# Kernel optimization log

Measured on AMD Instinct MI355X. Metric: run time of the kernel, lower is better.

## Reference

```python
"""Hybrid bidirectional encoder layer (parallel gated branches + product-key expert retrieval).

Inputs:
  x_prompt (BATCH, SEQ, D_MODEL), x_sample (DEC_BATCH, DEC_SEQ, D_MODEL), plus per-layer weights
  with a leading DEPTH axis (shared by both request groups).
Outputs:
  (y_prompt (BATCH, SEQ, D_MODEL), y_sample (DEC_BATCH, DEC_SEQ, D_MODEL)).

Per layer:
  h = RMSNorm(x); one combined projection h @ w_in -> [q | k | v | glu_a | glu_b | gates]
  branch A: Conformer conv module (GLU -> centred depthwise conv(31) -> LayerNorm -> swish -> pointwise to D_MODEL)
  branch B: dilated sliding-window attention, 3 head groups with (window, dilation) = (128,1),(512,4),(2048,16),
            partial rotary on the first quarter of each head dim; groups combined per head slot by softmax-denominator weights,
            then projected to D_MODEL
  merged = sigmoid(gate_B) * attn + sigmoid(gate_A) * conv; x = x + merged @ w_out
  x = x + PEER(RMSNorm(x))
Final RMSNorm.
"""
import jax, jax.numpy as jnp
from jax import lax
import numpy as np

D_MODEL = 1024
BATCH = 8
SEQ = 8192
DEPTH = 1
DEC_BATCH = 16
DEC_SEQ = 4096

HEAD_DIM = 64
N_GROUPS = 3
HEADS_PER_GROUP = 4
ATTN_WIDTH = N_GROUPS * HEADS_PER_GROUP * HEAD_DIM
ATTN_OUT_WIDTH = HEADS_PER_GROUP * HEAD_DIM
WINDOWS = (128, 512, 2048)
DILATIONS = (1, 4, 16)
ROT_DIM = HEAD_DIM // 4
ROPE_THETA = 500000.0
Q_BLOCK = 128
NEG_INF = -1e30
CONV_WIDTH = 512
CONV_KERNEL = 31
N_BRANCHES = 2
IN_COLS = 3 * ATTN_WIDTH + 2 * CONV_WIDTH + N_BRANCHES * D_MODEL
PEER_HEADS = 8
N_SUBKEYS = 128
N_EXPERTS = N_SUBKEYS * N_SUBKEYS
PEER_KEY_DIM = 256
PEER_TOPK = 16
TOKEN_BLOCK = 128
EPS = 1e-6


def rms_norm(x, g):
    xf = x.astype(jnp.float32)
    y = xf * lax.rsqrt(jnp.mean(xf * xf, axis=-1, keepdims=True) + EPS)
    return (y * g.astype(jnp.float32)).astype(x.dtype)


def partial_rotary(x, pos):
    half = ROT_DIM // 2
    inv = ROPE_THETA ** (-jnp.arange(half, dtype=jnp.float32) * 2.0 / ROT_DIM)
    ang = pos.astype(jnp.float32)[:, None] * inv[None, :]
    cos = jnp.cos(ang)[None, :, None, None, :]
    sin = jnp.sin(ang)[None, :, None, None, :]
    xf = x.astype(jnp.float32)
    x1 = xf[..., :half]
    x2 = xf[..., half:ROT_DIM]
    out = jnp.concatenate([x1 * cos - x2 * sin, x1 * sin + x2 * cos, xf[..., ROT_DIM:]], axis=-1)
    return out.astype(x.dtype)


def dilation_offsets():
    return np.stack([d * np.arange(-(w // (2 * d)), w // (2 * d) + 1)
                     for w, d in zip(WINDOWS, DILATIONS)]).astype(np.int32)


def dilated_attention(q, k, v):
    B, S = q.shape[0], q.shape[1]
    offs = jnp.asarray(dilation_offsets())
    scale = HEAD_DIM ** -0.5
    gather = jax.vmap(lambda t, ix: jnp.take(t, ix, axis=1), in_axes=(2, 0), out_axes=2)

    def block(i):
        start = i * Q_BLOCK
        pos = start + jnp.arange(Q_BLOCK, dtype=jnp.int32)
        idx = pos[None, :, None] + offs[:, None, :]
        valid = (idx >= 0) & (idx < S)
        idxc = jnp.clip(idx, 0, S - 1)
        qb = lax.dynamic_slice_in_dim(q, start, Q_BLOCK, axis=1)
        kb = gather(k, idxc)
        vb = gather(v, idxc)
        s = jnp.einsum('bqghd,bqgjhd->bqghj', qb, kb).astype(jnp.float32) * scale
        mask = jnp.transpose(valid, (1, 0, 2))[None, :, :, None, :]
        s = jnp.where(mask, s, NEG_INF)
        m = jnp.max(s, axis=-1, keepdims=True)
        p = jnp.exp(s - m)
        den = jnp.sum(p, axis=-1)
        o = jnp.einsum('bqghj,bqgjhd->bqghd', p.astype(vb.dtype), vb).astype(jnp.float32) / den[..., None]
        lse = m[..., 0] + jnp.log(den)
        w = jax.nn.softmax(lse, axis=2)
        out = jnp.sum(w[..., None] * o, axis=2)
        return out.astype(q.dtype)

    out = lax.map(block, jnp.arange(S // Q_BLOCK))
    return jnp.transpose(out, (1, 0, 2, 3, 4)).reshape(B, S, ATTN_OUT_WIDTH)


def conv_module(a, b, dw_w, dw_b, ln_g, ln_b, pw_w, pw_b):
    u = a * jax.nn.sigmoid(b)
    u = lax.conv_general_dilated(
        u, dw_w[:, None, :].astype(u.dtype), window_strides=(1,),
        padding=[(CONV_KERNEL // 2, CONV_KERNEL // 2)],
        dimension_numbers=('NWC', 'WIO', 'NWC'),
        feature_group_count=CONV_WIDTH) + dw_b
    uf = u.astype(jnp.float32)
    mu = jnp.mean(uf, axis=-1, keepdims=True)
    var = jnp.mean(jnp.square(uf - mu), axis=-1, keepdims=True)
    un = ((uf - mu) * lax.rsqrt(var + EPS) * ln_g.astype(jnp.float32) + ln_b.astype(jnp.float32)).astype(u.dtype)
    return jax.nn.silu(un) @ pw_w + pw_b


def peer(x, wq, keys, u, v):
    shape = x.shape
    t = x.reshape(-1, D_MODEL)
    n_blocks = t.shape[0] // TOKEN_BLOCK

    def block(xb):
        q = (xb @ wq).reshape(TOKEN_BLOCK, PEER_HEADS, 2, PEER_KEY_DIM // 2)
        s = jnp.einsum('thcd,hckd->thck', q, keys).astype(jnp.float32)
        s_top, i_top = lax.top_k(s, PEER_TOPK)
        cand = (s_top[:, :, 0, :, None] + s_top[:, :, 1, None, :]).reshape(TOKEN_BLOCK, PEER_HEADS, PEER_TOPK * PEER_TOPK)
        cand_id = (i_top[:, :, 0, :, None] * N_SUBKEYS + i_top[:, :, 1, None, :]).reshape(TOKEN_BLOCK, PEER_HEADS, PEER_TOPK * PEER_TOPK)
        best, sel = lax.top_k(cand, PEER_TOPK)
        ids = jnp.take_along_axis(cand_id, sel, axis=-1)
        g = jax.nn.softmax(best, axis=-1)
        u_sel = u[ids]
        v_sel = v[ids]
        act = jax.nn.gelu(jnp.einsum('td,thkd->thk', xb, u_sel).astype(jnp.float32), approximate=False)
        return jnp.einsum('thk,thkd->td', (g * act).astype(xb.dtype), v_sel)

    out = lax.map(block, t.reshape(n_blocks, TOKEN_BLOCK, D_MODEL))
    return out.reshape(shape)


def encoder_layer(x, norm1_g, w_in, b_gate, w_attn_up, conv_dw_w, conv_dw_b, conv_ln_g, conv_ln_b,
                  conv_pw_w, conv_pw_b, w_out, norm2_g, peer_wq, peer_keys, peer_u, peer_v):
    B, S, _ = x.shape
    h = rms_norm(x, norm1_g)
    proj = h @ w_in
    cuts = np.cumsum([ATTN_WIDTH, ATTN_WIDTH, ATTN_WIDTH, CONV_WIDTH, CONV_WIDTH]).tolist()
    q, k, vv, glu_a, glu_b, gates = jnp.split(proj, cuts, axis=-1)
    hs = (B, S, N_GROUPS, HEADS_PER_GROUP, HEAD_DIM)
    pos = jnp.arange(S, dtype=jnp.int32)
    q = partial_rotary(q.reshape(hs), pos)
    k = partial_rotary(k.reshape(hs), pos)
    attn = dilated_attention(q, k, vv.reshape(hs)) @ w_attn_up
    conv = conv_module(glu_a, glu_b, conv_dw_w, conv_dw_b, conv_ln_g, conv_ln_b, conv_pw_w, conv_pw_b)
    g = jax.nn.sigmoid((gates + b_gate).astype(jnp.float32)).astype(x.dtype).reshape(B, S, N_BRANCHES, D_MODEL)
    mixed = g[:, :, 0, :] * attn + g[:, :, 1, :] * conv
    x = x + mixed @ w_out
    x = x + peer(rms_norm(x, norm2_g), peer_wq, peer_keys, peer_u, peer_v)
    return x


def setup_inputs(seed: int = 0) -> dict:
    key = jax.random.key(seed)
    ks = jax.random.split(key, 20)
    f32 = jnp.float32
    nrm = lambda k, shape, s: jax.random.normal(k, shape, f32) * s
    L = DEPTH
    return {
        "x_prompt": nrm(ks[0], (BATCH, SEQ, D_MODEL), 1.0),
        "x_sample": nrm(ks[1], (DEC_BATCH, DEC_SEQ, D_MODEL), 1.0),
        "norm1_g": 1.0 + nrm(ks[2], (L, D_MODEL), 0.02),
        "w_in": nrm(ks[3], (L, D_MODEL, IN_COLS), D_MODEL ** -0.5),
        "b_gate": nrm(ks[4], (L, N_BRANCHES * D_MODEL), 0.02),
        "w_attn_up": nrm(ks[5], (L, ATTN_OUT_WIDTH, D_MODEL), ATTN_OUT_WIDTH ** -0.5),
        "conv_dw_w": nrm(ks[6], (L, CONV_KERNEL, CONV_WIDTH), CONV_KERNEL ** -0.5),
        "conv_dw_b": nrm(ks[7], (L, CONV_WIDTH), 0.02),
        "conv_ln_g": 1.0 + nrm(ks[8], (L, CONV_WIDTH), 0.02),
        "conv_ln_b": nrm(ks[9], (L, CONV_WIDTH), 0.02),
        "conv_pw_w": nrm(ks[10], (L, CONV_WIDTH, D_MODEL), CONV_WIDTH ** -0.5),
        "conv_pw_b": nrm(ks[11], (L, D_MODEL), 0.02),
        "w_out": nrm(ks[12], (L, D_MODEL, D_MODEL), D_MODEL ** -0.5),
        "norm2_g": 1.0 + nrm(ks[13], (L, D_MODEL), 0.02),
        "peer_wq": nrm(ks[14], (L, D_MODEL, PEER_HEADS * PEER_KEY_DIM), D_MODEL ** -0.5),
        "peer_keys": nrm(ks[15], (L, PEER_HEADS, 2, N_SUBKEYS, PEER_KEY_DIM // 2), (PEER_KEY_DIM // 2) ** -0.5),
        "peer_u": nrm(ks[16], (L, N_EXPERTS, D_MODEL), D_MODEL ** -0.5),
        "peer_v": nrm(ks[17], (L, N_EXPERTS, D_MODEL), (PEER_HEADS * PEER_TOPK) ** -0.5),
        "final_g": 1.0 + nrm(ks[18], (D_MODEL,), 0.02),
    }


def reference(x_prompt, x_sample, norm1_g, w_in, b_gate, w_attn_up, conv_dw_w, conv_dw_b, conv_ln_g,
              conv_ln_b, conv_pw_w, conv_pw_b, w_out, norm2_g, peer_wq, peer_keys, peer_u, peer_v, final_g):
    hp = x_prompt
    hsmp = x_sample
    for l in range(DEPTH):
        args = (norm1_g[l], w_in[l], b_gate[l], w_attn_up[l], conv_dw_w[l], conv_dw_b[l], conv_ln_g[l],
                conv_ln_b[l], conv_pw_w[l], conv_pw_b[l], w_out[l], norm2_g[l], peer_wq[l], peer_keys[l],
                peer_u[l], peer_v[l])
        hp = encoder_layer(hp, *args)
        hsmp = encoder_layer(hsmp, *args)
    y_prompt = rms_norm(hp, final_g)
    y_sample = rms_norm(hsmp, final_g)
    return (y_prompt, y_sample)
```

## Files before the change

### kernel.hip

```cpp
#include <hip/hip_runtime.h>
#include <hip/hip_cooperative_groups.h>
#include <cstdio>
#include <cmath>
#include <cstring>
namespace cg = cooperative_groups;

#define DI __device__ __forceinline__
typedef unsigned short bf16_t;
typedef short bf16x8 __attribute__((ext_vector_type(8)));
typedef short s16x4 __attribute__((ext_vector_type(4)));
typedef float f32x16 __attribute__((ext_vector_type(16)));
typedef __bf16 bf16v2 __attribute__((ext_vector_type(2)));
typedef float f32v2 __attribute__((ext_vector_type(2)));
typedef unsigned u32x4 __attribute__((ext_vector_type(4)));
typedef unsigned u32x2 __attribute__((ext_vector_type(2)));
#define SB_() __builtin_amdgcn_sched_barrier(0)
#define MFMA(a, b, c) __builtin_amdgcn_mfma_f32_32x32x16_bf16((a), (b), (c), 0, 0, 0)

constexpr int T_TOK = 131072;
constexpr int DM = 1024;
constexpr int NPANEL = T_TOK / 128;
constexpr int IN_COLS = 5376;
constexpr int N_EXP = 16384;

// ... 640 lines not shown
  (void)H; (void)Win; (void)Wup; (void)Pw; (void)Wout; (void)Wq; (void)Keys; (void)CA; (void)AOP; (void)LSE; (void)MIX; (void)QP; (void)topb; (void)sC;

DI void phase_combine(const Params& p) {
  bf16_t* AOP = (bf16_t*)(p.ws + OFF_AOP);
  const float* LSE = (const float*)(p.ws + OFF_LSE);
  for (int q = blockIdx.x * 256 + threadIdx.x; q < T_TOK * 32; q += gridDim.x * 256) {
    int t = q >> 5, c = q & 31, hh = c >> 3;
    float l0 = LSE[(size_t)t * 12 + hh], l1 = LSE[(size_t)t * 12 + 4 + hh], l2 = LSE[(size_t)t * 12 + 8 + hh];
    float m = fmaxf(l0, fmaxf(l1, l2));
    float e0 = __expf(l0 - m), e1 = __expf(l1 - m), e2 = __expf(l2 - m);
    float is = 1.0f / (e0 + e1 + e2);
    e0 *= is; e1 *= is; e2 *= is;
    bf16_t* base = AOP + (size_t)t * 768 + c * 8;
    u32x4 p0 = *(const u32x4*)base, p1 = *(const u32x4*)(base + 256), p2 = *(const u32x4*)(base + 512);
    unsigned a0[4] = {p0.x, p0.y, p0.z, p0.w}, a1[4] = {p1.x, p1.y, p1.z, p1.w}, a2[4] = {p2.x, p2.y, p2.z, p2.w};
    u32x4 o;
    unsigned ov[4];
#pragma unroll
    for (int j = 0; j < 4; ++j) {
      float lo = e0 * bf_lo(a0[j]) + e1 * bf_lo(a1[j]) + e2 * bf_lo(a2[j]);
      float hi = e0 * bf_hi(a0[j]) + e1 * bf_hi(a1[j]) + e2 * bf_hi(a2[j]);
      ov[j] = pack_bf16(lo, hi);
    }
    o.x = ov[0]; o.y = ov[1]; o.z = ov[2]; o.w = ov[3];
    *(u32x4*)base = o;
  }
}

DI void phase_mixed(const Params& p, char* smem) {
  const int tid = threadIdx.x;
  PANEL_PTRS
  const int xcd = blockIdx.x & 7, slot = blockIdx.x >> 3, nslots = gridDim.x >> 3;
  for (int g = slot; g < 128 * 8; g += nslots) {
    const int pc = g >> 6, rr_ = g & 63;
    const int nt = rr_ >> 3, panel = xcd * 128 + pc * 8 + (rr_ & 7);
    const int tbase = panel * 128;
    const bf16_t* Hp = H + (size_t)tbase * 1024;
#pragma unroll 1
    for (int pass = 0; pass < 2; ++pass) {
      const int c8 = tid & 15;
      {
        f32x16 acc[2][2];
        zero_acc(acc);
        gemm_tile(Hp, 1024, Win + (size_t)(3328 + pass * 1024 + nt * 128) * 1024, 1024, 1024, acc, smem);
        acc_to_lds(acc, sC);
        const float* bgp = p.b_gate + pass * 1024 + nt * 128 + c8 * 8;
        float4 b0 = *(const float4*)bgp, b1 = *(const float4*)(bgp + 4);
#pragma unroll 4
        for (int i = 0; i < 8; ++i) {
          int row = i * 16 + (tid >> 4);
          float v[8];
          ld8(sC + row * LDC + c8 * 8, v);
          v[0] = sigmoidf_(v[0] + b0.x); v[1] = sigmoidf_(v[1] + b0.y); v[2] = sigmoidf_(v[2] + b0.z); v[3] = sigmoidf_(v[3] + b0.w);
          v[4] = sigmoidf_(v[4] + b1.x); v[5] = sigmoidf_(v[5] + b1.y); v[6] = sigmoidf_(v[6] + b1.z); v[7] = sigmoidf_(v[7] + b1.w);
          *(u32x4*)(QP + row * 128 + c8 * 8) = pack8(v);
        }
      }
      {
        f32x16 acc[2][2];
        zero_acc(acc);
        {
          const bf16_t* A2 = pass ? CA + (size_t)tbase * 512 : AOP + (size_t)tbase * 768;
          const int lda2 = pass ? 512 : 768, K2 = pass ? 512 : 256;
          const bf16_t* B2 = pass ? Pw + (size_t)(nt * 128) * 512 : Wup + (size_t)(nt * 128) * 256;
          gemm_tile_s(A2, lda2, B2, K2, K2, acc, smem);
        }
        bf16_t* dstt = MIX + (size_t)tbase * 1024 + nt * 128;
        u32x4 gqa[8], oa[8];
#pragma unroll
        for (int i = 0; i < 8; ++i) {
          int row = i * 16 + (tid >> 4);
          gqa[i] = *(const u32x4*)(QP + row * 128 + c8 * 8);
          oa[i] = u32x4{0u, 0u, 0u, 0u};
          if (pass) oa[i] = *(const u32x4*)(dstt + (size_t)row * 1024 + c8 * 8);
        }
        SB_();
        acc_to_lds(acc, sC);
        float4 b0 = make_float4(0.f, 0.f, 0.f, 0.f), b1 = b0;
        if (pass) { const float* pbp = p.conv_pw_b + nt * 128 + c8 * 8; b0 = *(const float4*)pbp; b1 = *(const float4*)(pbp + 4); }
#pragma unroll
        for (int i = 0; i < 8; ++i) {
          int row = i * 16 + (tid >> 4);
          float v[8];
          ld8(sC + row * LDC + c8 * 8, v);
          const u32x4 gq = gqa[i];
          v[0] = (v[0] + b0.x) * bf_lo(gq.x); v[1] = (v[1] + b0.y) * bf_hi(gq.x);
          v[2] = (v[2] + b0.z) * bf_lo(gq.y); v[3] = (v[3] + b0.w) * bf_hi(gq.y);
          v[4] = (v[4] + b1.x) * bf_lo(gq.z); v[5] = (v[5] + b1.y) * bf_hi(gq.z);
          v[6] = (v[6] + b1.z) * bf_lo(gq.w); v[7] = (v[7] + b1.w) * bf_hi(gq.w);
          u32x4* dp = (u32x4*)(dstt + (size_t)row * 1024 + c8 * 8);
          {
            const u32x4 o = oa[i];
            v[0] += bf_lo(o.x); v[1] += bf_hi(o.x); v[2] += bf_lo(o.y); v[3] += bf_hi(o.y);
            v[4] += bf_lo(o.z); v[5] += bf_hi(o.z); v[6] += bf_lo(o.w); v[7] += bf_hi(o.w);
          }
          *dp = pack8(v);
        }
      }
    }
  }
}

DI void phase_x1(const Params& p, char* smem) {
  const int tid = threadIdx.x;
  PANEL_PTRS
  const int xcd = blockIdx.x & 7, slot = blockIdx.x >> 3, nslots = gridDim.x >> 3;
  for (int g = slot; g < 128 * 8; g += nslots) {
    const int pc = g >> 6, rr_ = g & 63;
    const int nt = rr_ >> 3, panel = xcd * 128 + pc * 8 + (rr_ & 7);
    const int tbase = panel * 128;
    f32x16 acc[2][2];
    zero_acc(acc);
    gemm_tile(MIX + (size_t)tbase * 1024, 1024, Wout + (size_t)(nt * 128) * 1024, 1024, 1024, acc, smem);
    const int c8 = tid & 15;
    float4 xa[8], xb[8];
#pragma unroll
    for (int i = 0; i < 8; ++i) {
      const float* xr = xrow_ptr(p, tbase + i * 16 + (tid >> 4)) + nt * 128 + c8 * 8;
      xa[i] = *(const float4*)xr; xb[i] = *(const float4*)(xr + 4);
    }
    SB_();
    acc_to_lds(acc, sC);
#pragma unroll
    for (int i = 0; i < 8; ++i) {
      int row = i * 16 + (tid >> 4);
      int t = tbase + row;
      float v[8];
      ld8(sC + row * LDC + c8 * 8, v);
      float* od = p.out + (size_t)t * 1024 + nt * 128 + c8 * 8;
      *(float4*)od = make_float4(v[0] + xa[i].x, v[1] + xa[i].y, v[2] + xa[i].z, v[3] + xa[i].w);
      *(float4*)(od + 4) = make_float4(v[4] + xb[i].x, v[5] + xb[i].y, v[6] + xb[i].z, v[7] + xb[i].w);
    }
  }
}

DI void phase_xn2(const Params& p) {
  bf16_t* H = (bf16_t*)(p.ws + OFF_H);
  const int lane = threadIdx.x & 63;
  for (int t = blockIdx.x * 4 + (threadIdx.x >> 6); t < T_TOK; t += gridDim.x * 4) {
    const float* xr = p.out + (size_t)t * 1024;
    float4 v[4];
    float ss = 0.f;
#pragma unroll
    for (int i = 0; i < 4; ++i) {
      v[i] = *(const float4*)(xr + i * 256 + lane * 4);
      ss += v[i].x * v[i].x + v[i].y * v[i].y + v[i].z * v[i].z + v[i].w * v[i].w;
    }
    ss = wave_sum(ss);
    float rstd = rsqrtf(ss * (1.0f / 1024.0f) + 1e-6f);
#pragma unroll
    for (int i = 0; i < 4; ++i) {
      float4 g = *(const float4*)(p.norm2_g + i * 256 + lane * 4);
      u32x2 o;
      o.x = pack_bf16(v[i].x * rstd * g.x, v[i].y * rstd * g.y);
      o.y = pack_bf16(v[i].z * rstd * g.z, v[i].w * rstd * g.w);
      *(u32x2*)(H + (size_t)t * 1024 + i * 256 + lane * 4) = o;
    }
  }
}

DI void phase_peerq(const Params& p, char* smem) {
  const int tid = threadIdx.x, lane = tid & 63, w = tid >> 6;
  PANEL_PTRS
  const int li16 = lane & 15, rg = lane >> 4, gbase = lane & 48;
  const unsigned pabp = slot_ab(li16 * 4) | (slot_ab(li16 * 4 + 1) << 8) | (slot_ab(li16 * 4 + 2) << 16) | (slot_ab(li16 * 4 + 3) << 24);
  const int xcd = blockIdx.x & 7, slot = blockIdx.x >> 3, nslots = gridDim.x >> 3;
  for (int g = slot; g < 128 * 8; g += nslots) {
    const int pc = g >> 6, rr_ = g & 63;
    const int hd = rr_ >> 3, panel = xcd * 128 + pc * 8 + (rr_ & 7);
    const int tbase = panel * 128;
    const bf16_t* Hp = H + (size_t)tbase * 1024;
#pragma unroll 1
    for (int c = 0; c < 2; ++c) {
      {
        f32x16 acc[2][2];
        zero_acc(acc);
        gemm_tile(Hp, 1024, Wq + (size_t)((hd * 2 + c) * 128) * 1024, 1024, 1024, acc, smem);
        acc_to_lds(acc, sC);
        store_tile_bf16(sC, QP, 128);
        __syncthreads();
      }
      {
        f32x16 acc[2][2];
        zero_acc(acc);
        gemm_tile_s(QP, 128, Keys + (size_t)(hd * 2 + c) * 128 * 128, 128, 128, acc, smem);
        acc_to_lds(acc, sC);
      }
#ifndef TOPK_REP
#define TOPK_REP 1
#endif
#pragma unroll 1
        for (int G_ = 0; G_ < 8 * TOPK_REP; ++G_) {
          const int row = w * 32 + (G_ & 7) * 4 + rg;
          unsigned k0mine = 0;
          if (c == 1) k0mine = topb[row * 16 + li16];
          unsigned v8[8];
          {
            float f[8];
            ld8(sC + row * LDC + li16 * 8, f);
#pragma unroll
            for (int q = 0; q < 8; ++q) v8[q] = (ord_key(f[q]) & ~127u) | (unsigned)(li16 * 8 + q);
          }
          const unsigned res = top16_from8(v8, li16);
          if (c == 0) {
            topb[row * 16 + li16] = res;
          } else {
            unsigned ck[4];
#pragma unroll
            for (int q = 0; q < 4; ++q) {
              const int a = (pabp >> (8 * q)) & 15, b = (pabp >> (8 * q + 4)) & 15;
              const unsigned ka = __shfl(k0mine, gbase | a), kb_ = __shfl(res, gbase | b);
              const float sum = ord_dec(ka & ~127u) + ord_dec(kb_ & ~127u);
              const int slot = li16 * 4 + q;
              ck[q] = slot < 50 ? ((ord_key(sum) & ~63u) | (unsigned)slot) : 0u;
            }
            const unsigned best = top16_from4(ck, li16);
            const int slot_b = (int)(best & 63u);
            const unsigned pk = __shfl(pabp, gbase | (slot_b >> 2));
            const unsigned ab = (pk >> (8 * (slot_b & 3))) & 255u;
            const unsigned i0 = __shfl(k0mine, gbase | (int)(ab & 15u)) & 127u;
            const unsigned i1 = __shfl(res, gbase | (int)(ab >> 4)) & 127u;
            const int id = (int)(i0 * 128u + i1);
            const float val = ord_dec(best & ~63u);
            const float top = __shfl(val, gbase);
            const float e = __expf(val - top);
            float es = e;
            es += __shfl_xor(es, 1); es += __shfl_xor(es, 2); es += __shfl_xor(es, 4); es += __shfl_xor(es, 8);
            char* rowp = (char*)(AOP + (size_t)(tbase + row) * 768);
            ((int*)(rowp + 512))[hd * 16 + li16] = id;
            ((float*)(rowp + 1024))[hd * 16 + li16] = e / es;
          }
        }
    }
  }
}

DI float gelu_exact(float x) { return 0.5f * x * (1.0f + erff(x * 0.70710678118654752f)); }
DI float dot2bf(unsigned a, unsigned b, float c) {
  return __builtin_amdgcn_fdot2_f32_bf16(__builtin_bit_cast(bf16v2, a), __builtin_bit_cast(bf16v2, b), c, false);
}
#define FMA2(a, b, c) __builtin_elementwise_fma((a), (b), (c))
#define CVT8(w, hi) __builtin_amdgcn_cvt_pk_f32_fp8((int)(w), (hi))
DI void peer_load_u(const unsigned char* UB, const int* idl, int ch, int sub, int li, u32x4 (&buf)[4][4]) {
#pragma unroll
  for (int g = 0; g < 4; ++g) {
    const int e = idl[(ch * 4 + g) * 4 + sub];
    const u32x4* urow = (const u32x4*)(UB + (size_t)e * 1024);
#pragma unroll
    for (int i = 0; i < 4; ++i) buf[g][i] = urow[i * 16 + li];
  }
}
DI void peer_comp_u(const u32x4 (&buf)[4][4], const f32v2 (&xf)[4][8], const float* gwl, float* cbuf, int ch, int sub, int li) {
  float mine = 0.f;
#pragma unroll
  for (int g = 0; g < 4; ++g) {
    f32v2 acc2 = {0.f, 0.f};
#pragma unroll
    for (int i = 0; i < 4; ++i) {
      acc2 = FMA2(CVT8(buf[g][i].x, false), xf[i][0], acc2);
      acc2 = FMA2(CVT8(buf[g][i].x, true), xf[i][1], acc2);
      acc2 = FMA2(CVT8(buf[g][i].y, false), xf[i][2], acc2);
      acc2 = FMA2(CVT8(buf[g][i].y, true), xf[i][3], acc2);
      acc2 = FMA2(CVT8(buf[g][i].z, false), xf[i][4], acc2);
      acc2 = FMA2(CVT8(buf[g][i].z, true), xf[i][5], acc2);
      acc2 = FMA2(CVT8(buf[g][i].w, false), xf[i][6], acc2);
      acc2 = FMA2(CVT8(buf[g][i].w, true), xf[i][7], acc2);
    }
    float acc = acc2.x + acc2.y;
    acc += __shfl_xor(acc, 1); acc += __shfl_xor(acc, 2); acc += __shfl_xor(acc, 4); acc += __shfl_xor(acc, 8);
    mine = (li == g) ? acc : mine;
  }
  if (li < 4) {
    const int j = (ch * 4 + li) * 4 + sub;
    cbuf[j] = gelu_exact(mine) * gwl[j] * (1.0f / V_SCALE);
  }
}
DI void peer_load_v(const unsigned char* VB, const int* idl, int ch, int lane, u32x4 (&buf)[16]) {
#pragma unroll
  for (int r = 0; r < 16; ++r) {
    const int e = idl[ch * 16 + r];
    buf[r] = ((const u32x4*)(VB + (size_t)e * 1024))[lane];
  }
}
DI void peer_comp_v(const u32x4 (&buf)[16], const float* cbuf, int ch, f32v2 (&o2)[8]) {
#pragma unroll
  for (int r = 0; r < 16; ++r) {
    const float c = cbuf[ch * 16 + r];
    const f32v2 c2 = {c, c};
    o2[0] = FMA2(c2, CVT8(buf[r].x, false), o2[0]);
    o2[1] = FMA2(c2, CVT8(buf[r].x, true), o2[1]);
    o2[2] = FMA2(c2, CVT8(buf[r].y, false), o2[2]);
    o2[3] = FMA2(c2, CVT8(buf[r].y, true), o2[3]);
    o2[4] = FMA2(c2, CVT8(buf[r].z, false), o2[4]);
    o2[5] = FMA2(c2, CVT8(buf[r].z, true), o2[5]);
    o2[6] = FMA2(c2, CVT8(buf[r].w, false), o2[6]);
    o2[7] = FMA2(c2, CVT8(buf[r].w, true), o2[7]);
  }
}
DI void wave_lds_sync() {
  __builtin_amdgcn_fence(__ATOMIC_RELEASE, "wavefront");
  __builtin_amdgcn_wave_barrier();
  __builtin_amdgcn_fence(__ATOMIC_ACQUIRE, "wavefront");
}
DI void phase_peer_u(const Params& p, char* smem) {
  const int tid = threadIdx.x, lane = tid & 63, w = tid >> 6, sub = lane >> 4, li = lane & 15;
  const bf16_t* XN = (const bf16_t*)(p.ws + OFF_H);
  const char* AOPc = p.ws + OFF_AOP;
  int* idl = (int*)smem + w * 384;
#pragma unroll 1
  for (int k = 0; k < 4; ++k) {
    const unsigned char* UBk = (const unsigned char*)(p.ws + OFF_UB) + (size_t)k * (N_EXP * 256);
#pragma unroll 1
    for (int t0 = blockIdx.x * 4 + w; t0 < T_TOK; t0 += gridDim.x * 4) {
      const int t = __builtin_amdgcn_readfirstlane(t0);
      const int* ids = (const int*)(AOPc + (size_t)t * 1536 + 512);
      const float* gw = (const float*)(AOPc + (size_t)t * 1536 + 1024);
      float* CBt = (float*)(p.ws + OFF_CB) + (size_t)t * 128;
      wave_lds_sync();
      { const int i0 = ids[lane], i1 = ids[64 + lane]; idl[lane] = i0; idl[64 + lane] = i1; }
      f32v2 xf[8];
      {
        const u32x4* xrow = (const u32x4*)(XN + (size_t)t * 1024 + k * 256 + li * 16);
        u32x4 a = xrow[0], b = xrow[1];
        const float sc = 1.0f / U_SCALE;
        xf[0] = f32v2{bf_lo(a.x) * sc, bf_hi(a.x) * sc}; xf[1] = f32v2{bf_lo(a.y) * sc, bf_hi(a.y) * sc};
        xf[2] = f32v2{bf_lo(a.z) * sc, bf_hi(a.z) * sc}; xf[3] = f32v2{bf_lo(a.w) * sc, bf_hi(a.w) * sc};
        xf[4] = f32v2{bf_lo(b.x) * sc, bf_hi(b.x) * sc}; xf[5] = f32v2{bf_lo(b.y) * sc, bf_hi(b.y) * sc};
        xf[6] = f32v2{bf_lo(b.z) * sc, bf_hi(b.z) * sc}; xf[7] = f32v2{bf_lo(b.w) * sc, bf_hi(b.w) * sc};
      }
      wave_lds_sync();
      u32x4 bA[16], bB[16];
#pragma unroll
      for (int g = 0; g < 16; ++g) bA[g] = *(const u32x4*)(UBk + (size_t)idl[g * 4 + sub] * 256 + li * 16);
#pragma unroll
      for (int g = 0; g < 16; ++g) bB[g] = *(const u32x4*)(UBk + (size_t)idl[(16 + g) * 4 + sub] * 256 + li * 16);
      const int j0 = li * 4 + sub, j1 = (16 + li) * 4 + sub;
      float pr0 = 0.f, pr1 = 0.f, gg0 = 0.f, gg1 = 0.f;
      if (k > 0) { pr0 = CBt[j0]; pr1 = CBt[j1]; }
      if (k == 3) { gg0 = gw[j0]; gg1 = gw[j1]; }
      SB_();
      float mine0 = 0.f, mine1 = 0.f;
#pragma unroll
      for (int g = 0; g < 16; ++g) {
        f32v2 acc2 = {0.f, 0.f};
        acc2 = FMA2(CVT8(bA[g].x, false), xf[0], acc2); acc2 = FMA2(CVT8(bA[g].x, true), xf[1], acc2);
        acc2 = FMA2(CVT8(bA[g].y, false), xf[2], acc2); acc2 = FMA2(CVT8(bA[g].y, true), xf[3], acc2);
        acc2 = FMA2(CVT8(bA[g].z, false), xf[4], acc2); acc2 = FMA2(CVT8(bA[g].z, true), xf[5], acc2);
        acc2 = FMA2(CVT8(bA[g].w, false), xf[6], acc2); acc2 = FMA2(CVT8(bA[g].w, true), xf[7], acc2);
        float acc = acc2.x + acc2.y;
        acc += __shfl_xor(acc, 1); acc += __shfl_xor(acc, 2); acc += __shfl_xor(acc, 4); acc += __shfl_xor(acc, 8);
        mine0 = (li == g) ? acc : mine0;
      }
#pragma unroll
      for (int g = 0; g < 16; ++g) {
        f32v2 acc2 = {0.f, 0.f};
        acc2 = FMA2(CVT8(bB[g].x, false), xf[0], acc2); acc2 = FMA2(CVT8(bB[g].x, true), xf[1], acc2);
        acc2 = FMA2(CVT8(bB[g].y, false), xf[2], acc2); acc2 = FMA2(CVT8(bB[g].y, true), xf[3], acc2);
        acc2 = FMA2(CVT8(bB[g].z, false), xf[4], acc2); acc2 = FMA2(CVT8(bB[g].z, true), xf[5], acc2);
        acc2 = FMA2(CVT8(bB[g].w, false), xf[6], acc2); acc2 = FMA2(CVT8(bB[g].w, true), xf[7], acc2);
        float acc = acc2.x + acc2.y;
        acc += __shfl_xor(acc, 1); acc += __shfl_xor(acc, 2); acc += __shfl_xor(acc, 4); acc += __shfl_xor(acc, 8);
        mine1 = (li == g) ? acc : mine1;
      }
      float c0 = pr0 + mine0, c1 = pr1 + mine1;
      if (k == 3) { c0 = gelu_exact(c0) * gg0 * (1.0f / V_SCALE); c1 = gelu_exact(c1) * gg1 * (1.0f / V_SCALE); }
      CBt[j0] = c0; CBt[j1] = c1;
    }
  }
}

DI void phase_peer_v(const Params& p, char* smem) {
  const int tid = threadIdx.x, lane = tid & 63, w = tid >> 6, sub = lane >> 4, li = lane & 15;
  const char* AOPc = p.ws + OFF_AOP;
  int* idl = (int*)smem + w * 384;
  float* cbuf = (float*)(idl + 256);
  float* SS = (float*)(p.ws + OFF_SS);
#pragma unroll 1
  for (int k = 0; k < 4; ++k) {
    const unsigned char* VBk = (const unsigned char*)(p.ws + OFF_VB) + (size_t)k * (N_EXP * 256);
#pragma unroll 1
    for (int t0 = blockIdx.x * 4 + w; t0 < T_TOK; t0 += gridDim.x * 4) {
      const int t = __builtin_amdgcn_readfirstlane(t0);
      const int* ids = (const int*)(AOPc + (size_t)t * 1536 + 512);
      const float* CBt = (const float*)(p.ws + OFF_CB) + (size_t)t * 128;
      wave_lds_sync();
      {
        const int i0 = ids[lane], i1 = ids[64 + lane];
        const float c0 = CBt[lane], c1 = CBt[64 + lane];
        idl[lane] = i0; idl[64 + lane] = i1; cbuf[lane] = c0; cbuf[64 + lane] = c1;
      }
      float* zp = p.out + (size_t)t * 1024 + k * 256 + li * 16 + sub * 4;
      const float4 x4 = *(const float4*)zp;
      wave_lds_sync();
      u32x4 bA[16], bB[16];
#pragma unroll
      for (int g = 0; g < 16; ++g) bA[g] = *(const u32x4*)(VBk + (size_t)idl[g * 4 + sub] * 256 + li * 16);
#pragma unroll
      for (int g = 0; g < 16; ++g) bB[g] = *(const u32x4*)(VBk + (size_t)idl[(16 + g) * 4 + sub] * 256 + li * 16);
      SB_();
      f32v2 o2[8];
#pragma unroll
      for (int i = 0; i < 8; ++i) o2[i] = f32v2{0.f, 0.f};
#pragma unroll
      for (int g = 0; g < 16; ++g) {
        const float c = cbuf[g * 4 + sub];
        const f32v2 c2 = {c, c};
        o2[0] = FMA2(c2, CVT8(bA[g].x, false), o2[0]); o2[1] = FMA2(c2, CVT8(bA[g].x, true), o2[1]);
        o2[2] = FMA2(c2, CVT8(bA[g].y, false), o2[2]); o2[3] = FMA2(c2, CVT8(bA[g].y, true), o2[3]);
        o2[4] = FMA2(c2, CVT8(bA[g].z, false), o2[4]); o2[5] = FMA2(c2, CVT8(bA[g].z, true), o2[5]);
        o2[6] = FMA2(c2, CVT8(bA[g].w, false), o2[6]); o2[7] = FMA2(c2, CVT8(bA[g].w, true), o2[7]);
      }
#pragma unroll
      for (int g = 0; g < 16; ++g) {
        const float c = cbuf[(16 + g) * 4 + sub];
        const f32v2 c2 = {c, c};
        o2[0] = FMA2(c2, CVT8(bB[g].x, false), o2[0]); o2[1] = FMA2(c2, CVT8(bB[g].x, true), o2[1]);
        o2[2] = FMA2(c2, CVT8(bB[g].y, false), o2[2]); o2[3] = FMA2(c2, CVT8(bB[g].y, true), o2[3]);
        o2[4] = FMA2(c2, CVT8(bB[g].z, false), o2[4]); o2[5] = FMA2(c2, CVT8(bB[g].z, true), o2[5]);
        o2[6] = FMA2(c2, CVT8(bB[g].w, false), o2[6]); o2[7] = FMA2(c2, CVT8(bB[g].w, true), o2[7]);
      }
      float o[16];
#pragma unroll
      for (int i = 0; i < 8; ++i) {
        float a = o2[i].x, b = o2[i].y;
        a += __shfl_xor(a, 16); a += __shfl_xor(a, 32);
        b += __shfl_xor(b, 16); b += __shfl_xor(b, 32);
        o[2 * i] = a; o[2 * i + 1] = b;
      }
      float4 z;
      z.x = x4.x + (sub == 0 ? o[0] : sub == 1 ? o[4] : sub == 2 ? o[8] : o[12]);
      z.y = x4.y + (sub == 0 ? o[1] : sub == 1 ? o[5] : sub == 2 ? o[9] : o[13]);
      z.z = x4.z + (sub == 0 ? o[2] : sub == 1 ? o[6] : sub == 2 ? o[10] : o[14]);
      z.w = x4.w + (sub == 0 ? o[3] : sub == 1 ? o[7] : sub == 2 ? o[11] : o[15]);
      *(float4*)zp = z;
      float ss = wave_sum(z.x * z.x + z.y * z.y + z.z * z.z + z.w * z.w);
      if (lane == 0) SS[t] = (k == 0 ? 0.f : SS[t]) + ss;
    }
  }
  __syncthreads();
#pragma unroll 1
  for (int t0 = blockIdx.x * 4 + w; t0 < T_TOK; t0 += gridDim.x * 4) {
    const int t = __builtin_amdgcn_readfirstlane(t0);
    const float rstd = rsqrtf(SS[t] * (1.0f / 1024.0f) + 1e-6f);
    float* zo = p.out + (size_t)t * 1024;
#pragma unroll
    for (int q = 0; q < 4; ++q) {
      float4 z = *(const float4*)(zo + q * 256 + lane * 4);
      float4 g = *(const float4*)(p.final_g + q * 256 + lane * 4);
      *(float4*)(zo + q * 256 + lane * 4) = make_float4(z.x * rstd * g.x, z.y * rstd * g.y, z.z * rstd * g.z, z.w * rstd * g.w);
    }
  }
}

__global__ void __launch_bounds__(256, 2) mega_kernel(Params p) {
  __shared__ __attribute__((aligned(16))) char smem[SMEM_BYTES];
  cg::grid_group grid = cg::this_grid();
#ifndef PHASE_MASK
#define PHASE_MASK 31
#endif
  const int lo = p.phase_lo, hi = p.phase_hi;
#ifndef PROBE_DUP
#define PROBE_DUP 0
#endif
  if (PROBE_DUP & 1) {
    phase_prep(p, smem); grid.sync();
    phase_inproj(p, smem); grid.sync();
    phase_mixers(p, smem); grid.sync();
  }
  if (PROBE_DUP & 4) { phase_prep(p, smem); grid.sync(); phase_inproj(p, smem); grid.sync(); }
  if (PROBE_DUP & 8) { phase_prep(p, smem); grid.sync(); }
  if (lo <= 0 && 0 < hi) { if (PHASE_MASK & 1) phase_prep(p, smem); if (1 < hi) grid.sync(); }
  if (lo <= 1 && 1 < hi) { if (PHASE_MASK & 2) phase_inproj(p, smem); if (2 < hi) grid.sync(); }
  if (lo <= 2 && 2 < hi) { if (PHASE_MASK & 4) phase_mixers(p, smem); if (3 < hi) grid.sync(); }
  if (lo <= 3 && 3 < hi) {
    if (PHASE_MASK & 8) {
      phase_combine(p); grid.sync();
      phase_mixed(p, smem); grid.sync();
      phase_x1(p, smem); grid.sync();
      phase_xn2(p); grid.sync();
      phase_peerq(p, smem);
    }
    if (4 < hi) grid.sync();
  }
  if (lo <= 4 && 4 < hi) { if (PHASE_MASK & 16) { phase_peer_u(p, smem); grid.sync(); phase_peer_v(p, smem); } }
}

extern "C" void kernel_launch(void* const* d_in, const int* in_sizes, int n_in, void* d_out, int out_size,
                              void* d_ws, size_t ws_size, hipStream_t stream) {
  (void)in_sizes; (void)n_in; (void)out_size;
  if (ws_size < WS_NEED) {
    fprintf(stderr, "workspace too small: %zu < %zu\n", ws_size, (size_t)WS_NEED);
    return;
  }
  static int grid_blocks = 0;
  if (!grid_blocks) {
    int dev = 0, cus = 0, per_cu = 0;
    hipGetDevice(&dev);
    hipDeviceGetAttribute(&cus, hipDeviceAttributeMultiprocessorCount, dev);
    hipOccupancyMaxActiveBlocksPerMultiprocessor(&per_cu, mega_kernel, 256, 0);
    if (per_cu < 1) per_cu = 1;
    if (per_cu > 2) per_cu = 2;
    grid_blocks = cus * per_cu;
    if (grid_blocks > 512) grid_blocks = 512;
  }
  Params p;
  memset(&p, 0, sizeof(p));
  const float** pp = (const float**)&p;
  for (int i = 0; i < 19; ++i) pp[i] = (const float*)d_in[i];
  p.out = (float*)d_out;
  p.ws = (char*)d_ws;
  { float* f = &p.if0; for (int i = 0; i < 8; ++i) f[i] = (float)pow(500000.0, -(double)i * 2.0 / 16.0); }
  p.phase_lo = 0;
  p.phase_hi = 5;
  void* args[] = {&p};
  hipError_t e = hipLaunchCooperativeKernel((void*)mega_kernel, dim3(grid_blocks), dim3(256), args, 0, stream);
  if (e != hipSuccess) fprintf(stderr, "cooperative launch failed: %s (grid %d)\n", hipGetErrorString(e), grid_blocks);
}
```

Baseline: 9.057 ms.

## Software-pipeline PEER U gathers across tokens and use DPP reductions

Restructures the PEER up-projection loop so expert-row gathers run as a rotating 4-deep pipeline of 4-row chunks. The next token's ids and input row are prefetched into a double-buffered LDS id table, so the gathers for the following token are issued while the current token is still computing. The cross-lane 16-way sums switch from shfl_xor to DPP row operations. This is meant to hide gather latency and cut register pressure from the old 32-register gather buffer, at the cost of more complex control flow and extra LDS per wave. It also adds compile flags to disable the U or V phases for probing.

```diff
diff --git a/kernel.hip b/kernel.hip
--- a/kernel.hip
+++ b/kernel.hip
@@ -966,69 +966,99 @@
   __builtin_amdgcn_wave_barrier();
   __builtin_amdgcn_fence(__ATOMIC_ACQUIRE, "wavefront");
 }
+DI float dpp_sum16(float x) {
+  x += __builtin_bit_cast(float, __builtin_amdgcn_update_dpp(0, __builtin_bit_cast(int, x), 0xB1, 0xF, 0xF, false));
+  x += __builtin_bit_cast(float, __builtin_amdgcn_update_dpp(0, __builtin_bit_cast(int, x), 0x4E, 0xF, 0xF, false));
+  x += __builtin_bit_cast(float, __builtin_amdgcn_update_dpp(0, __builtin_bit_cast(int, x), 0x141, 0xF, 0xF, false));
+  x += __builtin_bit_cast(float, __builtin_amdgcn_update_dpp(0, __builtin_bit_cast(int, x), 0x140, 0xF, 0xF, false));
+  return x;
+}
+#define PEER_DOT8(B, ACC) { \
+    f32v2 a2_ = {0.f, 0.f}; \
+    a2_ = FMA2(CVT8((B).x, false), xf[0], a2_); a2_ = FMA2(CVT8((B).x, true), xf[1], a2_); \
+    a2_ = FMA2(CVT8((B).y, false), xf[2], a2_); a2_ = FMA2(CVT8((B).y, true), xf[3], a2_); \
+    a2_ = FMA2(CVT8((B).z, false), xf[4], a2_); a2_ = FMA2(CVT8((B).z, true), xf[5], a2_); \
+    a2_ = FMA2(CVT8((B).w, false), xf[6], a2_); a2_ = FMA2(CVT8((B).w, true), xf[7], a2_); \
+    ACC = dpp_sum16(a2_.x + a2_.y); }
+#define PEER_AXPY8(B, C) { \
+    const f32v2 c2_ = {(C), (C)}; \
+    o2[0] = FMA2(c2_, CVT8((B).x, false), o2[0]); o2[1] = FMA2(c2_, CVT8((B).x, true), o2[1]); \
+    o2[2] = FMA2(c2_, CVT8((B).y, false), o2[2]); o2[3] = FMA2(c2_, CVT8((B).y, true), o2[3]); \
+    o2[4] = FMA2(c2_, CVT8((B).z, false), o2[4]); o2[5] = FMA2(c2_, CVT8((B).z, true), o2[5]); \
+    o2[6] = FMA2(c2_, CVT8((B).w, false), o2[6]); o2[7] = FMA2(c2_, CVT8((B).w, true), o2[7]); }
+#define PEER_LD4(BUF, TAB, IDV, Q) { _Pragma("unroll") for (int g_ = 0; g_ < 4; ++g_) \
+    BUF[g_] = *(const u32x4*)((TAB) + (size_t)(IDV)[((Q) * 4 + g_) * 4 + sub] * 256 + li * 16); }
+
 DI void phase_peer_u(const Params& p, char* smem) {
   const int tid = threadIdx.x, lane = tid & 63, w = tid >> 6, sub = lane >> 4, li = lane & 15;
   const bf16_t* XN = (const bf16_t*)(p.ws + OFF_H);
   const char* AOPc = p.ws + OFF_AOP;
-  int* idl = (int*)smem + w * 384;
+  int* idl = (int*)smem + w * 512;
+  const int tstride = gridDim.x * 4, tfirst = __builtin_amdgcn_readfirstlane(blockIdx.x * 4 + w);
 #pragma unroll 1
   for (int k = 0; k < 4; ++k) {
     const unsigned char* UBk = (const unsigned char*)(p.ws + OFF_UB) + (size_t)k * (N_EXP * 256);
+    u32x4 b0[4], b1[4], b2[4], b3[4];
+    u32x4 xa, xb;
+    wave_lds_sync();
+    {
+      const int* ids = (const int*)(AOPc + (size_t)tfirst * 1536 + 512);
+      const int i0 = ids[lane], i1 = ids[64 + lane];
+      idl[lane] = i0; idl[64 + lane] = i1;
+      const u32x4* xrow = (const u32x4*)(XN + (size_t)tfirst * 1024 + k * 256 + li * 16);
+      xa = xrow[0]; xb = xrow[1];
+    }
+    wave_lds_sync();
+    PEER_LD4(b0, UBk, idl, 0); PEER_LD4(b1, UBk, idl, 1); PEER_LD4(b2, UBk, idl, 2);
+    int cur = 0;
 #pragma unroll 1
-    for (int t0 = blockIdx.x * 4 + w; t0 < T_TOK; t0 += gridDim.x * 4) {
+    for (int t0 = tfirst; t0 < T_TOK; t0 += tstride) {
       const int t = __builtin_amdgcn_readfirstlane(t0);
-      const int* ids = (const int*)(AOPc + (size_t)t * 1536 + 512);
+      const int tn = t + tstride;
+      const bool has_next = tn < T_TOK;
+      const int* idc = idl + cur * 128;
+      int* idn = idl + (cur ^ 1) * 128;
       const float* gw = (const float*)(AOPc + (size_t)t * 1536 + 1024);
       float* CBt = (float*)(p.ws + OFF_CB) + (size_t)t * 128;
-      wave_lds_sync();
-      { const int i0 = ids[lane], i1 = ids[64 + lane]; idl[lane] = i0; idl[64 + lane] = i1; }
       f32v2 xf[8];
       {
-        const u32x4* xrow = (const u32x4*)(XN + (size_t)t * 1024 + k * 256 + li * 16);
-        u32x4 a = xrow[0], b = xrow[1];
         const float sc = 1.0f / U_SCALE;
-        xf[0] = f32v2{bf_lo(a.x) * sc, bf_hi(a.x) * sc}; xf[1] = f32v2{bf_lo(a.y) * sc, bf_hi(a.y) * sc};
-        xf[2] = f32v2{bf_lo(a.z) * sc, bf_hi(a.z) * sc}; xf[3] = f32v2{bf_lo(a.w) * sc, bf_hi(a.w) * sc};
-        xf[4] = f32v2{bf_lo(b.x) * sc, bf_hi(b.x) * sc}; xf[5] = f32v2{bf_lo(b.y) * sc, bf_hi(b.y) * sc};
-        xf[6] = f32v2{bf_lo(b.z) * sc, bf_hi(b.z) * sc}; xf[7] = f32v2{bf_lo(b.w) * sc, bf_hi(b.w) * sc};
+        xf[0] = f32v2{bf_lo(xa.x) * sc, bf_hi(xa.x) * sc}; xf[1] = f32v2{bf_lo(xa.y) * sc, bf_hi(xa.y) * sc};
+        xf[2] = f32v2{bf_lo(xa.z) * sc, bf_hi(xa.z) * sc}; xf[3] = f32v2{bf_lo(xa.w) * sc, bf_hi(xa.w) * sc};
+        xf[4] = f32v2{bf_lo(xb.x) * sc, bf_hi(xb.x) * sc}; xf[5] = f32v2{bf_lo(xb.y) * sc, bf_hi(xb.y) * sc};
+        xf[6] = f32v2{bf_lo(xb.z) * sc, bf_hi(xb.z) * sc}; xf[7] = f32v2{bf_lo(xb.w) * sc, bf_hi(xb.w) * sc};
       }
-      wave_lds_sync();
-      u32x4 bA[16], bB[16];
-#pragma unroll
-      for (int g = 0; g < 16; ++g) bA[g] = *(const u32x4*)(UBk + (size_t)idl[g * 4 + sub] * 256 + li * 16);
-#pragma unroll
-      for (int g = 0; g < 16; ++g) bB[g] = *(const u32x4*)(UBk + (size_t)idl[(16 + g) * 4 + sub] * 256 + li * 16);
+      int ni0 = 0, ni1 = 0;
+      if (has_next) {
+        const int* idsn = (const int*)(AOPc + (size_t)tn * 1536 + 512);
+        ni0 = idsn[lane]; ni1 = idsn[64 + lane];
+        const u32x4* xrow = (const u32x4*)(XN + (size_t)tn * 1024 + k * 256 + li * 16);
+        xa = xrow[0]; xb = xrow[1];
+      }
       const int j0 = li * 4 + sub, j1 = (16 + li) * 4 + sub;
       float pr0 = 0.f, pr1 = 0.f, gg0 = 0.f, gg1 = 0.f;
       if (k > 0) { pr0 = CBt[j0]; pr1 = CBt[j1]; }
       if (k == 3) { gg0 = gw[j0]; gg1 = gw[j1]; }
+      float mine0 = 0.f, mine1 = 0.f, acc;
+#define U_STEP(C, BC, BP, MINE, GB) \
+      if ((C) + 3 < 8) { PEER_LD4(BP, UBk, idc, (C) + 3); } else if (has_next) { PEER_LD4(BP, UBk, idn, (C) + 3 - 8); } \
+      SB_(); \
+      _Pragma("unroll") for (int g = 0; g < 4; ++g) { PEER_DOT8(BC[g], acc); MINE = (li == (GB) + g) ? acc : MINE; } \
       SB_();
-      float mine0 = 0.f, mine1 = 0.f;
-#pragma unroll
-      for (int g = 0; g < 16; ++g) {
-        f32v2 acc2 = {0.f, 0.f};
-        acc2 = FMA2(CVT8(bA[g].x, false), xf[0], acc2); acc2 = FMA2(CVT8(bA[g].x, true), xf[1], acc2);
-        acc2 = FMA2(CVT8(bA[g].y, false), xf[2], acc2); acc2 = FMA2(CVT8(bA[g].y, true), xf[3], acc2);
-        acc2 = FMA2(CVT8(bA[g].z, false), xf[4], acc2); acc2 = FMA2(CVT8(bA[g].z, true), xf[5], acc2);
-        acc2 = FMA2(CVT8(bA[g].w, false), xf[6], acc2); acc2 = FMA2(CVT8(bA[g].w, true), xf[7], acc2);
-        float acc = acc2.x + acc2.y;
-        acc += __shfl_xor(acc, 1); acc += __shfl_xor(acc, 2); acc += __shfl_xor(acc, 4); acc += __shfl_xor(acc, 8);
-        mine0 = (li == g) ? acc : mine0;
-      }
-#pragma unroll
-      for (int g = 0; g < 16; ++g) {
-        f32v2 acc2 = {0.f, 0.f};
-        acc2 = FMA2(CVT8(bB[g].x, false), xf[0], acc2); acc2 = FMA2(CVT8(bB[g].x, true), xf[1], acc2);
-        acc2 = FMA2(CVT8(bB[g].y, false), xf[2], acc2); acc2 = FMA2(CVT8(bB[g].y, true), xf[3], acc2);
-        acc2 = FMA2(CVT8(bB[g].z, false), xf[4], acc2); acc2 = FMA2(CVT8(bB[g].z, true), xf[5], acc2);
-        acc2 = FMA2(CVT8(bB[g].w, false), xf[6], acc2); acc2 = FMA2(CVT8(bB[g].w, true), xf[7], acc2);
-        float acc = acc2.x + acc2.y;
-        acc += __shfl_xor(acc, 1); acc += __shfl_xor(acc, 2); acc += __shfl_xor(acc, 4); acc += __shfl_xor(acc, 8);
-        mine1 = (li == g) ? acc : mine1;
-      }
+      U_STEP(0, b0, b3, mine0, 0)
+      U_STEP(1, b1, b0, mine0, 4)
+      U_STEP(2, b2, b1, mine0, 8)
+      U_STEP(3, b3, b2, mine0, 12)
+      if (has_next) { idn[lane] = ni0; idn[64 + lane] = ni1; }
+      wave_lds_sync();
+      U_STEP(4, b0, b3, mine1, 0)
+      U_STEP(5, b1, b0, mine1, 4)
+      U_STEP(6, b2, b1, mine1, 8)
+      U_STEP(7, b3, b2, mine1, 12)
       float c0 = pr0 + mine0, c1 = pr1 + mine1;
       if (k == 3) { c0 = gelu_exact(c0) * gg0 * (1.0f / V_SCALE); c1 = gelu_exact(c1) * gg1 * (1.0f / V_SCALE); }
       CBt[j0] = c0; CBt[j1] = c1;
+      cur ^= 1;
     }
   }
 }
@@ -1146,7 +1176,15 @@
     }
     if (4 < hi) grid.sync();
   }
-  if (lo <= 4 && 4 < hi) { if (PHASE_MASK & 16) { phase_peer_u(p, smem); grid.sync(); phase_peer_v(p, smem); } }
+  if (lo <= 4 && 4 < hi) { if (PHASE_MASK & 16) {
+#ifndef NO_PU
+phase_peer_u(p, smem);
+#endif
+grid.sync();
+#ifndef NO_PV
+phase_peer_v(p, smem);
+#endif
+ } }
 }
 
 extern "C" void kernel_launch(void* const* d_in, const int* in_sizes, int n_in, void* d_out, int out_size,
```

Result: no change. 8.905 ms (-1.7%).
